# Optimization experiments

Hardware: AMD Instinct MI355X
Metric: run time of the kernel (lower is better)

The kernel has to match this reference:

```python
import math
import jax, jax.numpy as jnp
from jax import lax


D_MODEL = 1024
BATCH = 8
SEQ = 8192
DEPTH = 2

GRID_W = 64
CTX_LEN = 256
N_BRANCH = 4
BR_WIDTH = 256
MLA_HEADS = 4
MLA_NOPE = 64
MLA_ROPE = 32
MLA_V = 64
MLA_Q_LORA = 256
MLA_KV_LORA = 128
GMLP_GROUPS = 4
GMLP_CHUNK = 128
DIFF_HEADS = 4
DIFF_D = 32
DN_HEADS = 4
DN_DK = 64
DN_DV = 64
DN_CONV = 3
DN_CHUNK = 64

Q_BLOCK = 128
ROPE_BASE = 10000.0
LN_EPS = 1e-6
DEEPNORM_ALPHA = (2 * DEPTH) ** 0.25
DEEPNORM_BETA = (8 * DEPTH) ** -0.25

MLA_COLS = MLA_Q_LORA + MLA_KV_LORA + MLA_ROPE
GMLP_COLS = 2 * BR_WIDTH
DIFF_COLS = 3 * DIFF_HEADS * 2 * DIFF_D
DN_COLS = 3 * BR_WIDTH + 4 * DN_HEADS
GATE_COLS = N_BRANCH * BR_WIDTH
IN_COLS = MLA_COLS + GMLP_COLS + DIFF_COLS + DN_COLS + GATE_COLS
IN_SPLITS = [MLA_COLS, MLA_COLS + GMLP_COLS, MLA_COLS + GMLP_COLS + DIFF_COLS,
             MLA_COLS + GMLP_COLS + DIFF_COLS + DN_COLS]


def layer_norm(x):
    xf = x.astype(jnp.float32)
    mu = jnp.mean(xf, -1, keepdims=True)
    var = jnp.mean(jnp.square(xf - mu), -1, keepdims=True)
    return ((xf - mu) * lax.rsqrt(var + LN_EPS)).astype(x.dtype)


def rms_norm(x, g):
    xf = x.astype(jnp.float32)
    return (xf * lax.rsqrt(jnp.mean(xf * xf, -1, keepdims=True) + LN_EPS)).astype(x.dtype) * g


def l2_normalize(x):
    xf = x.astype(jnp.float32)
    return (xf * lax.rsqrt(jnp.sum(xf * xf, -1, keepdims=True) + LN_EPS)).astype(x.dtype)


def axial_angles(n, rot_dim):
    rows = n // GRID_W
    row = jnp.repeat(jnp.arange(rows, dtype=jnp.float32), GRID_W)
    col = jnp.tile(jnp.arange(GRID_W, dtype=jnp.float32), rows)
    axis_dim = rot_dim // 2
    inv_freq = ROPE_BASE ** (-jnp.arange(0, axis_dim, 2, dtype=jnp.float32) / axis_dim)
    return row[:, None] * inv_freq, col[:, None] * inv_freq


def rope_1d(x, ang):
    cos = jnp.cos(ang)[None, :, None, :].astype(x.dtype)
    sin = jnp.sin(ang)[None, :, None, :].astype(x.dtype)
    x1, x2 = jnp.split(x, 2, axis=-1)
    return jnp.concatenate([x1 * cos - x2 * sin, x2 * cos + x1 * sin], -1)


def rope_2d(x, angles):
    ang_row, ang_col = angles
    xr, xc = jnp.split(x, 2, axis=-1)
    return jnp.concatenate([rope_1d(xr, ang_row), rope_1d(xc, ang_col)], -1)


def sweep_query_blocks(fn, *qs):
    b, t = qs[0].shape[:2]
    nb = t // Q_BLOCK
    blocks = tuple(jnp.swapaxes(q.reshape(b, nb, Q_BLOCK, *q.shape[2:]), 0, 1) for q in qs)
    out = lax.map(lambda blk: fn(*blk), blocks)
    return jnp.swapaxes(out, 0, 1).reshape(b, t, *out.shape[3:])


def softmax_probs(q, k, scale):
    s = jnp.einsum('bqhd,bkhd->bhqk', q, k).astype(jnp.float32) * scale
    return jax.nn.softmax(s, axis=-1)


def mla_project(p, q_norm, w_uq, kv_norm, w_ukv, angles):
    b, t = p.shape[:2]
    cq, ckv, kr = jnp.split(p, [MLA_Q_LORA, MLA_Q_LORA + MLA_KV_LORA], -1)
    q = (rms_norm(cq, q_norm) @ w_uq).reshape(b, t, MLA_HEADS, MLA_NOPE + MLA_ROPE)
    q_nope, q_rope = jnp.split(q, [MLA_NOPE], -1)
    kv = (rms_norm(ckv, kv_norm) @ w_ukv).reshape(b, t, MLA_HEADS, MLA_NOPE + MLA_V)
    k_nope, v = jnp.split(kv, [MLA_NOPE], -1)
    kr = kr[:, :, None, :]
    if angles is not None:
        q_rope = rope_2d(q_rope, angles)
        kr = rope_2d(kr, angles)
    q = jnp.concatenate([q_nope, q_rope], -1)
    k = jnp.concatenate([k_nope, jnp.broadcast_to(kr, (b, t, MLA_HEADS, MLA_ROPE))], -1)
    return q, k, v


def mla_branch(px, pc, angles, q_norm, w_uq, kv_norm, w_ukv, need_ctx):
    b, t = px.shape[:2]
    qx, kx, vx = mla_project(px, q_norm, w_uq, kv_norm, w_ukv, angles)
    qc, kc, vc = mla_project(pc, q_norm, w_uq, kv_norm, w_ukv, None)
    scale = (MLA_NOPE + MLA_ROPE) ** -0.5

    def attend(k, v):
        def block(qb):
            p = softmax_probs(qb, k, scale).astype(v.dtype)
            return jnp.einsum('bhqk,bkhd->bqhd', p, v)
        return block

    k_all = jnp.concatenate([kx, kc], 1)
    v_all = jnp.concatenate([vx, vc], 1)
    yx = sweep_query_blocks(attend(k_all, v_all), qx).reshape(b, t, BR_WIDTH)
    yc = sweep_query_blocks(attend(kc, vc), qc).reshape(b, pc.shape[1], BR_WIDTH) if need_ctx else None
    return yx, yc


def gmlp_branch(p, ln_g, w_s, b_s):
    b, t = p.shape[:2]
    z = jax.nn.gelu(p)
    u, v = jnp.split(z, 2, -1)
    v = layer_norm(v) * ln_g
    v = v.reshape(b, t // GMLP_CHUNK, GMLP_CHUNK, GMLP_GROUPS, BR_WIDTH // GMLP_GROUPS)
    v = jnp.einsum('gpq,bnqgc->bnpgc', w_s, v) + b_s.T[:, :, None]
    return u * v.reshape(b, t, BR_WIDTH)


def diff_project(p, angles):
    b, t = p.shape[:2]
    q, k, v = jnp.split(p, [2 * DIFF_HEADS * DIFF_D, 4 * DIFF_HEADS * DIFF_D], -1)
    q = q.reshape(b, t, DIFF_HEADS, 2, DIFF_D)
    k = k.reshape(b, t, DIFF_HEADS, 2, DIFF_D)
    q1, q2, k1, k2 = q[..., 0, :], q[..., 1, :], k[..., 0, :], k[..., 1, :]
    if angles is not None:
        q1, q2, k1, k2 = (rope_2d(a, angles) for a in (q1, q2, k1, k2))
    return q1, q2, k1, k2, v.reshape(b, t, DIFF_HEADS, 2 * DIFF_D)


def diff_branch(px, pc, angles, lq1, lk1, lq2, lk2, norm_g, lam_init, need_ctx):
    b, t = px.shape[:2]
    lam = (jnp.exp(jnp.sum((lq1 * lk1).astype(jnp.float32)))
           - jnp.exp(jnp.sum((lq2 * lk2).astype(jnp.float32))) + lam_init)
    scale = DIFF_D ** -0.5
    q1x, q2x, k1x, k2x, vx = diff_project(px, angles)
    q1c, q2c, k1c, k2c, vc = diff_project(pc, None)

    def attend(k1, k2, v):
        def block(q1b, q2b):
            p = softmax_probs(q1b, k1, scale) - lam * softmax_probs(q2b, k2, scale)
            return jnp.einsum('bhqk,bkhd->bqhd', p.astype(v.dtype), v)
        return block

    def finish(o):
        return (rms_norm(o, norm_g) * (1.0 - lam_init)).reshape(o.shape[0], o.shape[1], BR_WIDTH)

    k1_all = jnp.concatenate([k1x, k1c], 1)
    k2_all = jnp.concatenate([k2x, k2c], 1)
    v_all = jnp.concatenate([vx, vc], 1)
    yx = finish(sweep_query_blocks(attend(k1_all, k2_all, v_all), q1x, q2x))
    yc = finish(sweep_query_blocks(attend(k1c, k2c, vc), q1c, q2c)) if need_ctx else None
    return yx, yc


def short_conv(x, w):
    t = x.shape[1]
    pad = DN_CONV // 2
    xp = jnp.pad(x, ((0, 0), (pad, pad), (0, 0)))
    y = xp[:, 0:t] * w[0]
    for i in range(1, DN_CONV):
        y = y + xp[:, i:i + t] * w[i]
    return y


def dn_prep(p, conv_w, a_log, dt_bias):
    b, t = p.shape[:2]
    qkv, a, bb = jnp.split(p, [3 * BR_WIDTH, 3 * BR_WIDTH + 2 * DN_HEADS], -1)
    qkv = jax.nn.silu(short_conv(qkv, conv_w))
    q, k, v = jnp.split(qkv, 3, -1)
    q = l2_normalize(q.reshape(b, t, DN_HEADS, DN_DK)) * (DN_DK ** -0.5)
    k = l2_normalize(k.reshape(b, t, DN_HEADS, DN_DK))
    v = v.reshape(b, t, DN_HEADS, DN_DV)
    a = a.reshape(b, t, 2, DN_HEADS).astype(jnp.float32)
    bb = bb.reshape(b, t, 2, DN_HEADS).astype(jnp.float32)
    g = -jnp.exp(a_log.astype(jnp.float32)) * jax.nn.softplus(a + dt_bias.astype(jnp.float32))
    beta = jax.nn.sigmoid(bb)
    return q, k, v, g, beta


def gated_delta_chunked(q, k, v, g, beta, s0):
    b, t, h, _ = q.shape
    dv = v.shape[-1]
    n = t // DN_CHUNK

    def chunked(a):
        a = a.astype(jnp.float32).reshape(b, n, DN_CHUNK, h, *a.shape[3:])
        return jnp.moveaxis(a, (1, 3), (0, 2))

    qc, kc, vc, gc, bc = chunked(q), chunked(k), chunked(v), chunked(g), chunked(beta)
    gam = jnp.cumsum(gc, -1)
    idx = jnp.arange(DN_CHUNK)
    incl = idx[:, None] >= idx[None, :]
    strict = idx[:, None] > idx[None, :]
    decay = jnp.exp(jnp.where(incl, gam[..., :, None] - gam[..., None, :], -jnp.inf))
    kb = kc * bc[..., None]
    a_mat = jnp.where(strict, jnp.einsum('nbhid,nbhjd->nbhij', kb, kc) * decay, 0.0)
    m = a_mat + jnp.eye(DN_CHUNK, dtype=jnp.float32)
    u = lax.linalg.triangular_solve(m, vc * bc[..., None], left_side=True, lower=True, unit_diagonal=True)
    w = lax.linalg.triangular_solve(m, kb * jnp.exp(gam)[..., None], left_side=True, lower=True,
                                    unit_diagonal=True)
    qk = jnp.where(incl, jnp.einsum('nbhid,nbhjd->nbhij', qc, kc) * decay, 0.0)
    q_dec = qc * jnp.exp(gam)[..., None]
    k_dec = kc * jnp.exp(gam[..., -1:] - gam)[..., None]
    last = jnp.exp(gam[..., -1])

    def step(s, xs):
        u_i, w_i, qk_i, qd_i, kd_i, last_i = xs
        v_new = u_i - jnp.einsum('bhcd,bhde->bhce', w_i, s)
        o_i = jnp.einsum('bhcd,bhde->bhce', qd_i, s) + jnp.einsum('bhij,bhje->bhie', qk_i, v_new)
        s = s * last_i[..., None, None] + jnp.einsum('bhcd,bhce->bhde', kd_i, v_new)
        return s, o_i

    s, o = lax.scan(step, s0.astype(jnp.float32), (u, w, qk, q_dec, k_dec, last))
    o = jnp.moveaxis(o, (0, 2), (1, 3)).reshape(b, t, h, dv)
    return o, s


def run_direction(q, k, v, g, beta, s0, d):
    if d == 0:
        return gated_delta_chunked(q, k, v, g[:, :, 0], beta[:, :, 0], s0)
    fl = lambda a: jnp.flip(a, 1)
    o, s = gated_delta_chunked(fl(q), fl(k), fl(v), fl(g[:, :, 1]), fl(beta[:, :, 1]), s0)
    return fl(o), s


def deltanet_branch(px, pc, conv_w, a_log, dt_bias, norm_g, need_ctx):
    b, t = px.shape[:2]
    qx, kx, vx, gx, bx = dn_prep(px, conv_w, a_log, dt_bias)
    qc, kc, vc, gcx, bcx = dn_prep(pc, conv_w, a_log, dt_bias)
    s0 = jnp.zeros((b, DN_HEADS, DN_DK, DN_DV), jnp.float32)
    oc_f, sc_f = run_direction(qc, kc, vc, gcx, bcx, s0, 0)
    oc_b, sc_b = run_direction(qc, kc, vc, gcx, bcx, s0, 1)
    ox_f, _ = run_direction(qx, kx, vx, gx, bx, sc_f, 0)
    ox_b, _ = run_direction(qx, kx, vx, gx, bx, sc_b, 1)

    def finish(o):
        return rms_norm(o.astype(px.dtype), norm_g).reshape(o.shape[0], o.shape[1], BR_WIDTH)

# ... rest of the reference not shown
```

## Files before the change

kernel.hip:

```cpp
#include <hip/hip_runtime.h>
#include <hip/hip_cooperative_groups.h>
#include <cstdio>
#include <cstdint>
namespace cg = cooperative_groups;
#ifndef EXP_ATTN2
#define EXP_ATTN2 0
#endif
#ifndef EXP_SCAN2
#define EXP_SCAN2 0
#endif
#ifndef EXP_DNL2
#define EXP_DNL2 0
#endif
#ifndef EXP_SYNC
#define EXP_SYNC 0
#endif
#ifndef EXP_WIN2
#define EXP_WIN2 0
#endif

__device__ __forceinline__ int otid() { int t = (int)threadIdx.x; asm volatile("" : "+v"(t)); return t; }
__device__ __forceinline__ int ogrid() { int t = (int)gridDim.x; asm volatile("" : "+s"(t)); return t; }
__device__ __forceinline__ int obid() { int t = (int)blockIdx.x; asm volatile("" : "+s"(t)); return t; }
namespace pg8 {
#define PG8_LAS __attribute__((address_space(3)))
typedef unsigned short bf16_t;
typedef short bf16x8 __attribute__((ext_vector_type(8)));
typedef float f32x4 __attribute__((ext_vector_type(4)));
typedef unsigned u32x4 __attribute__((ext_vector_type(4)));
constexpr int BM = 256, BK = 64, HALF = 128, HTB = HALF * BK * 2  , STAGE_BYTES = 8 * HTB, NXCD = 8, WGM = 8;

__host__ __device__ __forceinline__ int lds_byte(int r, int c) { const int st = (r >> 4) * 2 + (c >> 5), rr = r & 15, cc = c & 31, ob = rr * 64 + cc * 2; return st * 1024 + (ob ^ (((ob >> 9) & 1) << 5)); }
__host__ __device__ __forceinline__ void stage_rc(int b, int& R, int& C) { const int st = b / 1024, sb = b % 1024, swz = sb ^ (((sb >> 9) & 1) << 5); R = (st >> 1) * 16 + swz / 64; C = (st & 1) * 32 + (swz % 64) / 2; }
__host__ __device__ __forceinline__ int perm32(int rho) { const int n = rho >> 4, i = rho & 15; return 8 * (i >> 2) + 4 * n + (i & 3); }

struct Unit { int pm, pn; };
struct Gemm { const bf16_t* A; const bf16_t* Bt; int M, N, K; };

struct StaticOrder {
    int nM, nN, nwg, G, c;
    __host__ __device__ void init(int M, int N, int G_, int c_) { nM = M / BM; nN = N / BM; nwg = nM * nN; G = G_; c = c_; }
    __host__ __device__ bool next(int i, Unit& u) const {
        const long L = (long)i * G + c; if (L >= nwg) return false;
        int wgid = (int)L; { const int q = nwg / NXCD, r = nwg % NXCD, xcd = wgid % NXCD, off = wgid / NXCD; wgid = (xcd < r ? xcd * (q + 1) : r * (q + 1) + (xcd - r) * q) + off; }
// ... 427 lines not shown
struct EpiOut {
    static constexpr bool PERM = true, AFTER_DRAIN = false;
    const GAS float* xsrc; const GAS float* csrc; GAS float* xdst; GAS float* cdst; const GAS float* mod; int hf;
    __device__ __forceinline__ void operator()(const f32x4 (&acc)[2][2][4][2], const Unit& u, int wr, int wc, int fr, int fq) const {
        { const int t_ = otid(); wr = t_ >> 8; wc = (t_ >> 6) & 3; fr = t_ & 15; fq = (t_ >> 4) & 3; }
        const int row0 = u.pm * 256 + wr * 64 + fr, col0 = u.pn * 256 + wc * 32 + 8 * fq;
#pragma unroll
        for (int ai = 0; ai < 2; ++ai)
#pragma unroll
            for (int m = 0; m < 4; ++m) { const int r = row0 + ai * 128 + m * 16; const RowInfo ri = row_info(hf, r);
                const size_t ro = ri.isctx ? ((size_t)ri.b * CL + ri.t) * DM : ((size_t)ri.b * SEQ + ri.t) * DM;
                const GAS float* xs = (ri.isctx ? csrc : xsrc) + ro; GAS float* xd = (ri.isctx ? cdst : xdst) + ro;
                const GAS float* gt = mod + (size_t)(ri.isctx ? 8 : ri.b) * 3072 + 2048;
#pragma unroll
                for (int bj = 0; bj < 2; ++bj)
#pragma unroll
                    for (int n = 0; n < 2; ++n) { const int cc = col0 + bj * 128 + 4 * n;
                        const f32x4 xv = *(const GAS f32x4*)(xs + cc), g = *(const GAS f32x4*)(gt + cc);
                        const f32x4 z = xv * DN_ALPHA + g * acc[ai][bj][m][n];
                        *(GAS f32x4*)(xd + cc) = z; } }
    }
};

__device__ __forceinline__ void phase_prep_rows(const LAS Params& P, int l, int hf) {
    const int lane = otid() & 63, gw = obid() * 8 + (otid() >> 6), gs = ogrid() * 8;
    const GAS bf16_t* PA = (const GAS bf16_t*)(P.ws + WS_PA); GAS bf16_t* PC = (GAS bf16_t*)(P.ws + WS_PC); const GAS bf16_t* PD = (const GAS bf16_t*)(P.ws + WS_PD);
    GAS bf16_t* CQN = (GAS bf16_t*)(P.ws + WS_CQN); GAS bf16_t* CKVN = (GAS bf16_t*)(P.ws + WS_CKVN); GAS bf16_t* KR = (GAS bf16_t*)(P.ws + WS_KR);
    GAS bf16_t* DQ = (GAS bf16_t*)(P.ws + WS_DQ); GAS bf16_t* DK = (GAS bf16_t*)(P.ws + WS_DK); GAS bf16_t* DV = (GAS bf16_t*)(P.ws + WS_DV);
    GAS float* GG = (GAS float*)(P.ws + WS_GB); GAS float* BETA = (GAS float*)(P.ws + WS_GB_BETA);
    const GAS float* RC_ = (const GAS float*)(P.ws + WS_ROPE); const GAS float* RS_ = RC_ + SEQ * 16;
    for (int r = gw; r < RH; r += gs) {
        const RowInfo ri = row_info(hf, r);
        const GAS bf16_t* pa = PA + (size_t)r * 512;
        { const u32x2 w = *(const GAS u32x2*)(pa + 4 * lane); const float a0 = lo2f(w.x), a1 = hi2f(w.x), a2 = lo2f(w.y), a3 = hi2f(w.y);
          const float rs = rsqrtf(wsum(a0 * a0 + a1 * a1 + a2 * a2 + a3 * a3, lane) * (1.0f / 256.0f) + LN_EPS);
          const f32x4 g = *(const GAS f32x4*)(P.in[I_QNORM] + l * 256 + 4 * lane);
          u32x2 o; o.x = pk2(a0 * rs * g[0], a1 * rs * g[1]); o.y = pk2(a2 * rs * g[2], a3 * rs * g[3]);
          *(GAS u32x2*)(CQN + (size_t)r * 256 + 4 * lane) = o; }
        { const unsigned w = *(const GAS unsigned*)(pa + 256 + 2 * lane); const float a0 = lo2f(w), a1 = hi2f(w);
          const float rs = rsqrtf(wsum(a0 * a0 + a1 * a1, lane) * (1.0f / 128.0f) + LN_EPS);
          const float g0 = P.in[I_KVNORM][l * 128 + 2 * lane], g1 = P.in[I_KVNORM][l * 128 + 2 * lane + 1];
          *(GAS unsigned*)(CKVN + (size_t)r * 128 + 2 * lane) = pk2(a0 * rs * g0, a1 * rs * g1); }
        { const int d = lane & 31; float v = bf2f(pa[384 + d]); const float ot = shx(v, lane, 8);
          if (!ri.isctx) { const int ti = (d >> 4) * 8 + (d & 7); const float cs = RC_[ri.t * 16 + ti], sn = RS_[ri.t * 16 + ti];
              v = (d & 8) ? v * cs + ot * sn : v * cs - ot * sn; }
          if (lane < 32) KR[(size_t)r * 32 + d] = f2bf(v); }
        if (!ri.isctx) { GAS bf16_t* pk = PC + (size_t)r * 768 + 256 + 4 * lane; const u32x2 w = *(const GAS u32x2*)pk;
            float a[4] = {lo2f(w.x), hi2f(w.x), lo2f(w.y), hi2f(w.y)}; float o[4];
            const int d0 = (4 * lane) & 31;
#pragma unroll
            for (int e = 0; e < 4; ++e) { const float ot = shx(a[e], lane, 2); const int d = d0 + e, ti = (d >> 4) * 8 + (d & 7);
                const float cs = RC_[ri.t * 16 + ti], sn = RS_[ri.t * 16 + ti]; o[e] = (d & 8) ? a[e] * cs + ot * sn : a[e] * cs - ot * sn; }
            u32x2 ow; ow.x = pk2(o[0], o[1]); ow.y = pk2(o[2], o[3]); *(GAS u32x2*)pk = ow; }
        { const int seqlen = ri.isctx ? CL : SEQ; const bool hasp = ri.t > 0, hasn = ri.t < seqlen - 1;
          const GAS bf16_t* pd = PD + (size_t)r * 768; const GAS float* cw = P.in[I_CONVW] + (size_t)l * 3 * 768;
#pragma unroll
          for (int sec = 0; sec < 3; ++sec) { const int cb = sec * 256 + 4 * lane;
              const u32x2 wc = *(const GAS u32x2*)(pd + cb); u32x2 wp = (u32x2){0u, 0u}, wn = (u32x2){0u, 0u};
              if (hasp) wp = *(const GAS u32x2*)(pd - 768 + cb); if (hasn) wn = *(const GAS u32x2*)(pd + 768 + cb);
              const f32x4 w0 = *(const GAS f32x4*)(cw + cb), w1 = *(const GAS f32x4*)(cw + 768 + cb), w2 = *(const GAS f32x4*)(cw + 1536 + cb);
              float y[4];
              y[0] = lo2f(wp.x) * w0[0] + lo2f(wc.x) * w1[0] + lo2f(wn.x) * w2[0]; y[1] = hi2f(wp.x) * w0[1] + hi2f(wc.x) * w1[1] + hi2f(wn.x) * w2[1];
              y[2] = lo2f(wp.y) * w0[2] + lo2f(wc.y) * w1[2] + lo2f(wn.y) * w2[2]; y[3] = hi2f(wp.y) * w0[3] + hi2f(wc.y) * w1[3] + hi2f(wn.y) * w2[3];
#pragma unroll
              for (int e = 0; e < 4; ++e) y[e] = siluf(y[e]);
              if (sec < 2) { const float ss = gsum16(y[0] * y[0] + y[1] * y[1] + y[2] * y[2] + y[3] * y[3], lane); float sc = rsqrtf(ss + LN_EPS); if (sec == 0) sc *= 0.125f;
#pragma unroll
                  for (int e = 0; e < 4; ++e) y[e] *= sc; }
              u32x2 o; o.x = pk2(y[0], y[1]); o.y = pk2(y[2], y[3]);
              GAS bf16_t* dst = sec == 0 ? DQ : (sec == 1 ? DK : DV); *(GAS u32x2*)(dst + (size_t)r * 256 + 4 * lane) = o; }
// ... 191 lines not shown
    constexpr int DQK = DIFF ? 32 : 96, NKS = DQK / 16, KP = DQK + 8, VP = 72;
    constexpr int KBUF = 64 * KP * 2, VBUF = 64 * VP * 2, BUF = KBUF + VBUF;
    const int tid = otid(), lane = tid & 63, wid = tid >> 6, r32 = lane & 31, hh = lane >> 5;
    const float scale = (DIFF ? 0.17677669529663687f : 0.10206207261596575f) * LOG2E;
    const GAS bf16_t* PC = (const GAS bf16_t*)(P.ws + WS_PC); const GAS bf16_t* Qm = (const GAS bf16_t*)(P.ws + WS_Q); const GAS bf16_t* KV = (const GAS bf16_t*)(P.ws + WS_KV); const GAS bf16_t* KR = (const GAS bf16_t*)(P.ws + WS_KR);
    const GAS float* RC_ = (const GAS float*)(P.ws + WS_ROPE); const GAS float* RS_ = RC_ + SEQ * 16;
    bf16x8 qf[NKS];
    { const int qrow = r0 + 32 * wid + r32; const int tq = tq0 + 32 * wid + r32;
      const GAS bf16_t* qp = DIFF ? PC + (size_t)qrow * 768 + (head * 2 + map) * 32 : Qm + (size_t)qrow * 512 + head * 96;
#pragma unroll
      for (int ks = 0; ks < NKS; ++ks) { const u32x4 w = *(const GAS u32x4*)(qp + 16 * ks + 8 * hh);
          float v[8] = {lo2f(w.x), hi2f(w.x), lo2f(w.y), hi2f(w.y), lo2f(w.z), hi2f(w.z), lo2f(w.w), hi2f(w.w)};
          if (ks >= NKS - 2) { const int half = ks - (NKS - 2);
#pragma unroll
              for (int j = 0; j < 8; ++j) { const float ot = shx(v[j], lane, 32);
                  if (!isctx) { const float cs = RC_[tq * 16 + half * 8 + j], sn = RS_[tq * 16 + half * 8 + j]; v[j] = hh ? v[j] * cs + ot * sn : v[j] * cs - ot * sn; } } }
          union { u32x4 u; bf16x8 b; } t; t.u.x = pk2(v[0] * scale, v[1] * scale); t.u.y = pk2(v[2] * scale, v[3] * scale); t.u.z = pk2(v[4] * scale, v[5] * scale); t.u.w = pk2(v[6] * scale, v[7] * scale);
          qf[ks] = t.b; } }
    O[0] = (f32x16)(0.f); O[1] = (f32x16)(0.f);
    float mrun = 0.f, lrun = 0.f;
    bf16x8 kone = (bf16x8)(0), qneg = (bf16x8)(0); if (hh == 0) kone[0] = (short)0x3f80;
    const int kt0 = isctx ? 128 : 0, kt1 = 132;
    u32x4 kregA[2], vregA, kregB[2], vregB;
    const GAS bf16_t* pk0; const GAS bf16_t* pk1; const GAS bf16_t* pv; int ik0, ik1, iv; int lk0, lk1, lv;
    const int ka0 = DIFF ? ((tid & 255) >> 2) : (tid / 12), kc0 = DIFF ? (tid & 3) : (tid % 12), ka1 = ((tid & 255) + 512) / 12, kc1 = ((tid & 255) + 512) % 12, va = tid >> 3, vc = tid & 7;
    const bool has0 = DIFF ? (tid < 256) : true, has1 = DIFF ? false : (tid + 512 < 768);
#define ATT_REBASE(kt_) do { const size_t rb_ = (kt_) < 128 ? (size_t)(bl * SEQ + (kt_) * 64) : (size_t)(RX + bl * CL + ((kt_) - 128) * 64); \
        if constexpr (DIFF) { pk0 = PC + (rb_ + ka0) * 768 + 256 + (head * 2 + map) * 32 + 8 * kc0; ik0 = 64 * 768; pk1 = pk0; ik1 = 0; pv = PC + (rb_ + va) * 768 + 512 + head * 64 + 8 * vc; iv = 64 * 768; } \
        else { if (kc0 < 8) { pk0 = KV + (rb_ + ka0) * 512 + head * 128 + 8 * kc0; ik0 = 64 * 512; } else { pk0 = KR + (rb_ + ka0) * 32 + 8 * (kc0 - 8); ik0 = 64 * 32; } \
               if (kc1 < 8) { pk1 = KV + (rb_ + ka1) * 512 + head * 128 + 8 * kc1; ik1 = 64 * 512; } else { pk1 = KR + (rb_ + ka1) * 32 + 8 * (kc1 - 8); ik1 = 64 * 32; } \
               pv = KV + (rb_ + va) * 512 + head * 128 + 64 + 8 * vc; iv = 64 * 512; } } while (0)
#define ATT_GLOAD(kt_, kreg, vreg) do { if ((kt_) == 128) ATT_REBASE(128); \
        kreg[0] = *(const GAS u32x4*)pk0; if constexpr (!DIFF) kreg[1] = *(const GAS u32x4*)pk1; vreg = *(const GAS u32x4*)pv; if ((kt_) + 1 < kt1) { pk0 += ik0; pk1 += ik1; pv += iv; } } while (0)
#define ATT_LSTORE(buf_, kreg, vreg) do { LAS bf16_t* b_ = (LAS bf16_t*)(lds + (buf_) * BUF); \
        if (has0) *(LAS u32x4*)(b_ + lk0) = kreg[0]; if (has1) *(LAS u32x4*)(b_ + lk1) = kreg[1]; *(LAS u32x4*)(b_ + lv) = vreg; } while (0)
    lk0 = ka0 * KP + 8 * kc0; lk1 = ka1 * KP + 8 * kc1; lv = KBUF / 2 + va * VP + 8 * vc;
    ATT_REBASE(kt0);
    ATT_GLOAD(kt0, kregA, vregA); ATT_GLOAD(kt0 + 1, kregB, vregB);
#define ATT_BODY(kt, buf, kreg, vreg) do { \
        ATT_LSTORE(buf, kreg, vreg); \
        __syncthreads(); \
        ATT_GLOAD(kt + 2, kreg, vreg); \
        const LAS bf16_t* Kb = (const LAS bf16_t*)(lds + buf * BUF); const LAS bf16_t* Vb = (const LAS bf16_t*)(lds + buf * BUF + KBUF); \
        f32x16 st[2]; \
        bf16x8 kfr[2][NKS]; \
        _Pragma("unroll") \
        for (int j2 = 0; j2 < 2; ++j2) \
        _Pragma("unroll") \
            for (int ks = 0; ks < NKS; ++ks) kfr[j2][ks] = *(const LAS bf16x8*)(Kb + (32 * j2 + r32) * KP + 16 * ks + 8 * hh); \
        _Pragma("unroll") \
        for (int j2 = 0; j2 < 2; ++j2) { st[j2] = (f32x16)(0.f); \
        _Pragma("unroll") \
            for (int ks = 0; ks < NKS; ++ks) st[j2] = __builtin_amdgcn_mfma_f32_32x32x16_bf16(kfr[j2][ks], qf[ks], st[j2], 0, 0, 0); \
            st[j2] = __builtin_amdgcn_mfma_f32_32x32x16_bf16(kone, qneg, st[j2], 0, 0, 0); } \
        s16x4 vfr[2][2][2][2];                             \
        _Pragma("unroll") \
        for (int j2 = 0; j2 < 2; ++j2) \
        _Pragma("unroll") \
            for (int s = 0; s < 2; ++s) { const int kb = 32 * j2 + 16 * s + 4 * hh + ((lane & 15) >> 2); \
        _Pragma("unroll") \
                for (int dt = 0; dt < 2; ++dt) { const int dcol = 32 * dt + 16 * ((lane >> 4) & 1) + 4 * (lane & 3); \
                    vfr[j2][s][dt][0] = tr_read(Vb + kb * VP + dcol); vfr[j2][s][dt][1] = tr_read(Vb + (kb + 8) * VP + dcol); } } \
        float mx = fmaxf(st[0][0], st[1][0]); \
        _Pragma("unroll") \
        for (int i = 1; i < 16; ++i) { mx = fmaxf(mx, st[0][i]); mx = fmaxf(mx, st[1][i]); } \
        mx = fmaxf(mx, shx(mx, lane, 32));                                          \
        const bool first = kt == kt0; \
        if (first || __builtin_amdgcn_ballot_w64(mx > 8.0f) != 0ull) {              \
            const float want = mrun + (first ? mx : fmaxf(mx, 0.f)); const float mnew = bf2f(f2bf(want)); const float up = mnew - mrun, alpha = __builtin_amdgcn_exp2f(-up); \
            mrun = mnew; lrun *= alpha; O[0] *= alpha; O[1] *= alpha; st[0] -= up; st[1] -= up; if (hh == 0) qneg[0] = (short)f2bf(-mnew); \
        } \
        float ps0 = 0.f, ps1 = 0.f, ps2 = 0.f, ps3 = 0.f; \
        _Pragma("unroll") \
        for (int j2 = 0; j2 < 2; ++j2) \
        _Pragma("unroll") \
            for (int i = 0; i < 16; i += 4) { const float p0 = __builtin_amdgcn_exp2f(st[j2][i]), p1 = __builtin_amdgcn_exp2f(st[j2][i + 1]), p2 = __builtin_amdgcn_exp2f(st[j2][i + 2]), p3 = __builtin_amdgcn_exp2f(st[j2][i + 3]); \
                st[j2][i] = p0; st[j2][i + 1] = p1; st[j2][i + 2] = p2; st[j2][i + 3] = p3; ps0 += p0; ps1 += p1; ps2 += p2; ps3 += p3; } \
        lrun += (ps0 + ps1) + (ps2 + ps3); \
        _Pragma("unroll") \
        for (int j2 = 0; j2 < 2; ++j2) \
        _Pragma("unroll") \
            for (int s = 0; s < 2; ++s) { union { u32x4 u; bf16x8 b; } pf; \
                pf.u.x = cvt_pk_bf16(st[j2][8 * s], st[j2][8 * s + 1]); pf.u.y = cvt_pk_bf16(st[j2][8 * s + 2], st[j2][8 * s + 3]); pf.u.z = cvt_pk_bf16(st[j2][8 * s + 4], st[j2][8 * s + 5]); pf.u.w = cvt_pk_bf16(st[j2][8 * s + 6], st[j2][8 * s + 7]); \
        _Pragma("unroll") \
                for (int dt = 0; dt < 2; ++dt) { const s16x4 a0 = vfr[j2][s][dt][0], a1 = vfr[j2][s][dt][1]; \
                    bf16x8 af; af[0] = a0[0]; af[1] = a0[1]; af[2] = a0[2]; af[3] = a0[3]; af[4] = a1[0]; af[5] = a1[1]; af[6] = a1[2]; af[7] = a1[3]; \
                    O[dt] = __builtin_amdgcn_mfma_f32_32x32x16_bf16(af, pf.b, O[dt], 0, 0, 0); } } \
    } while (0)
    for (int kt2 = kt0; kt2 < kt1; kt2 += 2) { ATT_BODY(kt2, 0, kregA, vregA); ATT_BODY((kt2 + 1), 1, kregB, vregB); }
#undef ATT_BODY
    const float lt = lrun + shx(lrun, lane, 32); const float inv = 1.0f / lt;
    O[0] *= inv; O[1] *= inv;
    __syncthreads();
#undef ATT_REBASE
#undef ATT_GLOAD
#undef ATT_LSTORE
}

__device__ __forceinline__ void attn_unit(const LAS Params& P, LAS unsigned char* lds, int l, int hf, int kind, int bl, int head, int qb, bool isctx) {
    const int lane = otid() & 63, wid = otid() >> 6, r32 = lane & 31, hh = lane >> 5;
    const int r0 = isctx ? RX + bl * CL : bl * SEQ + qb * 256; const int tq0 = qb * 256;
    const GAS bf16_t* PG = (const GAS bf16_t*)(P.ws + WS_PG);
    const size_t row = (size_t)(r0 + 32 * wid + r32);
    if (kind == 0) {
        f32x16 O[2]; attn_pass<false>(P, lds, bl, head, 0, r0, isctx, tq0, O);
        GAS bf16_t* Y0 = (GAS bf16_t*)(P.ws + WS_Y);
#pragma unroll
        for (int dt = 0; dt < 2; ++dt)
#pragma unroll
            for (int rg = 0; rg < 4; ++rg) { const int d0 = 32 * dt + 8 * rg + 4 * hh; const u32x2 gw = *(const GAS u32x2*)(PG + row * 1024 + head * 64 + d0);
                u32x2 o; o.x = pk2(O[dt][4 * rg] * siluf(lo2f(gw.x)), O[dt][4 * rg + 1] * siluf(hi2f(gw.x))); o.y = pk2(O[dt][4 * rg + 2] * siluf(lo2f(gw.y)), O[dt][4 * rg + 3] * siluf(hi2f(gw.y)));
                *(GAS u32x2*)(Y0 + row * 256 + head * 64 + d0) = o; }
    } else {
        const float lam_init = 0.8f - 0.6f * __expf(-0.3f * (float)l);
        float d1 = 0.f, d2 = 0.f; if (lane < 32) { d1 = P.in[I_LQ1][l * 32 + lane] * P.in[I_LK1][l * 32 + lane]; d2 = P.in[I_LQ2][l * 32 + lane] * P.in[I_LK2][l * 32 + lane]; }
        const float lam = __expf(wsum(d1, lane)) - __expf(wsum(d2, lane)) + lam_init;
        f32x16 O1[2], O2[2];
        attn_pass<true>(P, lds, bl, head, 0, r0, isctx, tq0, O1);
        attn_pass<true>(P, lds, bl, head, 1, r0, isctx, tq0, O2);
        float ss = 0.f;
#pragma unroll
        for (int dt = 0; dt < 2; ++dt)
#pragma unroll
            for (int i = 0; i < 16; ++i) { const float o = O1[dt][i] - lam * O2[dt][i]; O1[dt][i] = o; ss += o * o; }
        ss += shx(ss, lane, 32);
        const float rs = rsqrtf(ss * (1.0f / 64.0f) + LN_EPS) * (1.0f - lam_init);
        GAS bf16_t* Y2 = (GAS bf16_t*)(P.ws + WS_Y) + (size_t)2 * RH * 256;
#pragma unroll
        for (int dt = 0; dt < 2; ++dt)
#pragma unroll
            for (int rg = 0; rg < 4; ++rg) { const int d0 = 32 * dt + 8 * rg + 4 * hh; const u32x2 gw = *(const GAS u32x2*)(PG + row * 1024 + 512 + head * 64 + d0);
                const f32x4 ng = *(const GAS f32x4*)(P.in[I_DNORM] + l * 64 + d0);
                u32x2 o; o.x = pk2(O1[dt][4 * rg] * rs * ng[0] * siluf(lo2f(gw.x)), O1[dt][4 * rg + 1] * rs * ng[1] * siluf(hi2f(gw.x)));
                o.y = pk2(O1[dt][4 * rg + 2] * rs * ng[2] * siluf(lo2f(gw.y)), O1[dt][4 * rg + 3] * rs * ng[3] * siluf(hi2f(gw.y)));
                *(GAS u32x2*)(Y2 + row * 256 + head * 64 + d0) = o; }
    }
}

__device__ __forceinline__ void phase_attn(const LAS Params& P, LAS unsigned char* lds, int l, int hf, bool need_ctx, GAS unsigned* ctr, bool do_scan = true) {
    if (do_scan && obid() < 32) dn_scan_wg(P, lds, obid());
#if EXP_SCAN2
    if (obid() < 32) { __syncthreads(); dn_scan_wg(P, lds, obid()); }
#endif
    const int q0 = obid() & 7;
    const int nper = 128 + (need_ctx ? 4 : 0);
    LAS int* su = (LAS int*)(lds + LDS_BYTES - 64);
    for (int dq = 0; dq < 8; ++dq) { const int q = (q0 + dq) & 7;
        for (;;) {
            __syncthreads();
            if (otid() == 0) su[0] = (int)atomicAdd((unsigned*)(ctr + q * 16), 1u);
            __syncthreads();
            const int v = su[0];
            if (v >= nper) break;
            if (v < 128) { const int g = q + 8 * (v >> 5), kind = g < 16 ? 1 : 0, w = g & 15; attn_unit(P, lds, l, hf, kind, w >> 2, w & 3, v & 31, false); }
            else { const int g = q + 8 * (v - 128), kind = g < 16 ? 1 : 0, w = g & 15; attn_unit(P, lds, l, hf, kind, w >> 2, w & 3, 0, true); }
        } }
}

__device__ __forceinline__ void phase_dn_finish(const LAS Params& P, int l, int nrows) {
    const int lane = otid() & 63, gw = obid() * 8 + (otid() >> 6), gs = ogrid() * 8;
    const GAS bf16_t* OF = (const GAS bf16_t*)(P.ws + WS_OF); const GAS bf16_t* OB = (const GAS bf16_t*)(P.ws + WS_OB); const GAS bf16_t* PG = (const GAS bf16_t*)(P.ws + WS_PG);
    GAS bf16_t* Y3 = (GAS bf16_t*)(P.ws + WS_Y) + (size_t)3 * RH * 256;
    for (int r = gw; r < nrows; r += gs) {
        const u32x2 a = *(const GAS u32x2*)(OF + (size_t)r * 256 + 4 * lane), b = *(const GAS u32x2*)(OB + (size_t)r * 256 + 4 * lane), gw4 = *(const GAS u32x2*)(PG + (size_t)r * 1024 + 768 + 4 * lane);
        float o[4] = {lo2f(a.x) + lo2f(b.x), hi2f(a.x) + hi2f(b.x), lo2f(a.y) + lo2f(b.y), hi2f(a.y) + hi2f(b.y)};
        const float rs = rsqrtf(gsum16(o[0] * o[0] + o[1] * o[1] + o[2] * o[2] + o[3] * o[3], lane) * (1.0f / 64.0f) + LN_EPS);
        const f32x4 ng = *(const GAS f32x4*)(P.in[I_DNNORM] + l * 64 + ((4 * lane) & 63));
        u32x2 w; w.x = pk2(o[0] * rs * ng[0] * siluf(lo2f(gw4.x)), o[1] * rs * ng[1] * siluf(hi2f(gw4.x))); w.y = pk2(o[2] * rs * ng[2] * siluf(lo2f(gw4.y)), o[3] * rs * ng[3] * siluf(hi2f(gw4.y)));
        *(GAS u32x2*)(Y3 + (size_t)r * 256 + 4 * lane) = w;
    }
}

__device__ __forceinline__ void phase_ln_out(const LAS Params& P, int l, int hf, int nrows) {
// ... 67 lines not shown
            asm volatile("s_waitcnt vmcnt(0)" ::: "memory");
            const unsigned og = xb_add(&bar[XB_TOP], 1u);
            const unsigned tg = og / nx;
            if (og + 1u == (tg + 1u) * nx) xb_add(&bar[XB_TOPGEN], 1u);
            else XB_SPIN(xb_ld(&bar[XB_TOPGEN]) == tg, bar);
            __builtin_amdgcn_fence(__ATOMIC_ACQUIRE, "agent");
            xb_add(&bar[XB_XGEN(b.x)], 1u);
            asm volatile("s_waitcnt vmcnt(0)" ::: "memory");
        } else {
            XB_SPIN(xb_ld(&bar[XB_XGEN(b.x)]) == gen, bar);
            __builtin_amdgcn_fence(__ATOMIC_ACQUIRE, "agent");
            asm volatile("s_waitcnt vmcnt(0)" ::: "memory");
        }
    }
    __syncthreads();
}

constexpr int CW_BAR = 8192;
__device__ __forceinline__ void grid_bar(const LAS Params& P, LAS unsigned char* lds) {
    XcdBarrier b; b.bar = (unsigned*)(P.ws + WS_CTR) + CW_BAR; b.x = xb_xcc_id(); b.st = (volatile LAS unsigned*)(lds + LDS_BYTES - 32);
    xcd_barrier(b);
}
__global__ void __launch_bounds__(NTH, 2) fwd_megakernel(HostParams Pk) {
    extern __shared__ __attribute__((aligned(16))) unsigned char lds_raw[];
    LAS unsigned char* lds0 = (LAS unsigned char*)lds_raw;
    cg::grid_group grid = cg::this_grid();
    LAS Params* PL = (LAS Params*)(lds0 + LDS_BYTES - 512);
    if (threadIdx.x < sizeof(Params) / 8) ((LAS unsigned long long*)PL)[threadIdx.x] = ((const GAS unsigned long long*)&Pk)[threadIdx.x];
    __syncthreads();
    const LAS Params& P0 = *PL;
    if (threadIdx.x < 2) ((volatile LAS unsigned*)(lds0 + LDS_BYTES - 32))[threadIdx.x] = 0u;
    __syncthreads();
    (void)xcd_barrier_post((unsigned*)(P0.ws + WS_CTR) + CW_BAR, (volatile LAS unsigned*)(lds0 + LDS_BYTES - 32));
    phase0(P0, lds0);
    grid.sync();
#pragma unroll 1
    for (int it = 0; it < 2 * NLAYER; ++it) {
        int l = it >> 1, hf = it & 1; asm volatile("" : "+s"(l), "+s"(hf));
        LAS unsigned char* lds = lds0; asm volatile("" : "+s"(lds));
        const LAS Params& P = *(LAS Params*)(lds + LDS_BYTES - 512);
        const bool need_ctx = l < NLAYER - 1;
        {
            phase_h(P, l, hf);
            grid_bar(P, lds);
#if EXP_SYNC
            for (int q = 0; q < 10; ++q) grid_bar(P, lds);
#endif
            { Gemm g{(const bf16_t*)(P.ws + WS_H), (const bf16_t*)(P.ws + WS_WIN) + (size_t)l * NIN * 1024, RH, NIN, 1024}; StaticOrder S; S.init(RH, NIN, ogrid(), obid()); EpiWin E{P.ws};
              pg8::gemm_phase<EpiWin, StaticOrder, true, true>(lds, g, S, E);
#if EXP_WIN2
              __syncthreads(); pg8::gemm_phase<EpiWin, StaticOrder, true, true>(lds, g, S, E);
#endif
 }
            grid_bar(P, lds);
            phase_prep_rows(P, l, hf);
            phase_gmlp(P, l, hf, lds, need_ctx);
            grid_bar(P, lds);
            { Gemm g{(const bf16_t*)(P.ws + WS_CQN), (const bf16_t*)(P.ws + WS_WUQ) + (size_t)l * 512 * 256, RH, 512, 256}; StaticOrder S; S.init(RH, 512, ogrid(), obid()); EpiPlain E{(GAS bf16_t*)(P.ws + WS_Q), 512};
              pg8::gemm_phase<EpiPlain, StaticOrder, true, true>(lds, g, S, E); }
            { Gemm g{(const bf16_t*)(P.ws + WS_CKVN), (const bf16_t*)(P.ws + WS_WUKV) + (size_t)l * 512 * 128, RH, 512, 128}; StaticOrder S; S.init(RH, 512, ogrid(), obid()); EpiPlain E{(GAS bf16_t*)(P.ws + WS_KV), 512};
              pg8::gemm_phase<EpiPlain, StaticOrder, true, true>(lds, g, S, E); }
            __syncthreads();
            phase_dn_local(P, hf, lds);
#if EXP_DNL2
            __syncthreads(); phase_dn_local(P, hf, lds);
#endif
            grid_bar(P, lds);
            phase_attn(P, lds, l, hf, need_ctx, (GAS unsigned*)(P.ws + WS_CTR) + (l * 2 + hf) * 512);
            grid_bar(P, lds);
#if EXP_ATTN2
            phase_attn(P, lds, l, hf, need_ctx, (GAS unsigned*)(P.ws + WS_CTR) + (l * 2 + hf) * 512 + 256, false);
            grid_bar(P, lds);
#endif
            const int mrows = need_ctx ? RH : RX;
            phase_dn_finish(P, l, mrows);
#pragma unroll 1
            for (int i = 0; i < 4; ++i) {
                { Gemm g{(const bf16_t*)(P.ws + WS_Y) + (size_t)i * RH * 256, (const bf16_t*)(P.ws + WS_WBR) + ((size_t)l * 4 + i) * 1024 * 256, mrows, 1024, 256}; StaticOrder S; S.init(mrows, 1024, ogrid(), obid());
                  EpiPlain E{(GAS bf16_t*)(P.ws + WS_BI), 1024};
                  pg8::gemm_phase<EpiPlain, StaticOrder, true, true>(lds, g, S, E); }
                grid_bar(P, lds);
                { Gemm g{(const bf16_t*)(P.ws + WS_H), (const bf16_t*)(P.ws + WS_WG) + ((size_t)l * 4 + i) * 1024 * 1024, mrows, 1024, 1024}; StaticOrder S; S.init(mrows, 1024, ogrid(), obid());
                  EpiGate E{(const GAS bf16_t*)(P.ws + WS_BI), (GAS bf16_t*)(P.ws + WS_ACC), i == 0 ? 1 : 0};
                  pg8::gemm_phase<EpiGate, StaticOrder, true, true>(lds, g, S, E); }
                grid_bar(P, lds);
            }
            { Gemm g{(const bf16_t*)(P.ws + WS_ACC), (const bf16_t*)(P.ws + WS_WOUT) + (size_t)l * 1024 * 1024, mrows, 1024, 1024}; StaticOrder S; S.init(mrows, 1024, ogrid(), obid());
              EpiOut E{l == 0 ? P.in[I_X] : P.out, l == 0 ? P.in[I_CTX] : (const GAS float*)(P.ws + WS_CTX1), P.out, (GAS float*)(P.ws + WS_CTX1), (const GAS float*)(P.ws + WS_MOD) + (size_t)l * 9 * 3072, hf};
              pg8::gemm_phase<EpiOut, StaticOrder, true, true>(lds, g, S, E); }
            grid_bar(P, lds);
            phase_ln_out(P, l, hf, mrows);
        }
    }
}

extern "C" void kernel_launch(void* const* d_in, const int* in_sizes, int n_in, void* d_out, int out_size, void* d_ws, size_t ws_size, hipStream_t stream) {
    static int grid_blocks = 0;
    if (!grid_blocks) {
// ... 17 lines not shown
```

Measured before the change: 11.25 ms.

## Ping-pong attention waves so half compute while half load K/V tiles

Splits the attention inner loop into a score/fragment-load stage and a softmax/PV stage. The two halves of the workgroup's waves run these stages offset from each other, with extra barriers, so memory and LDS traffic overlap with MFMA work. K/V addressing switches from 64-bit pointers to 32-bit byte offsets from a single base, to relieve register pressure. Thread id is now rebuilt from the hardware wave id through an LDS table, and the epilogue's coordinates are computed after the attention passes to shorten live ranges. It also adds a debug-only EXP_ROWS2 duplicate-phase experiment. The schedule adds barriers and assumes the LDS table slot does not collide with other LDS use.

After: 11.17 ms. About the same (-0.8%).

```diff
diff --git a/kernel.hip b/kernel.hip
--- a/kernel.hip
+++ b/kernel.hip
@@ -18,8 +18,19 @@
 #ifndef EXP_WIN2
 #define EXP_WIN2 0
 #endif
-
-__device__ __forceinline__ int otid() { int t = (int)threadIdx.x; asm volatile("" : "+v"(t)); return t; }
+#ifndef EXP_ROWS2
+#define EXP_ROWS2 0
+#endif
+
+extern __shared__ __attribute__((aligned(16))) unsigned char lds_raw[];
+constexpr int LDS_WIDTAB = 140 * 1024 - 1024;
+__device__ __forceinline__ int otid() {
+    const unsigned hw = __builtin_amdgcn_s_getreg((5 << 11) | 4) & 63u;
+    int w = ((const __attribute__((address_space(3))) int*)lds_raw)[LDS_WIDTAB / 4 + hw];
+    w = __builtin_amdgcn_readfirstlane(w);
+    unsigned z = 0u; asm volatile("" : "+v"(z));
+    int t = (w << 6) | (int)__builtin_amdgcn_mbcnt_hi(~0u, __builtin_amdgcn_mbcnt_lo(~0u, z));
+    asm volatile("" : "+v"(t)); return t; }
 __device__ __forceinline__ int ogrid() { int t = (int)gridDim.x; asm volatile("" : "+s"(t)); return t; }
 __device__ __forceinline__ int obid() { int t = (int)blockIdx.x; asm volatile("" : "+s"(t)); return t; }
 namespace pg8 {
@@ -493,7 +504,7 @@
     }
 };
 
-__device__ __forceinline__ void phase_prep_rows(const LAS Params& P, int l, int hf) {
+__device__ __forceinline__ void phase_prep_rows(const LAS Params& P, int l, int hf, bool do_rope = true) {
     const int lane = otid() & 63, gw = obid() * 8 + (otid() >> 6), gs = ogrid() * 8;
     const GAS bf16_t* PA = (const GAS bf16_t*)(P.ws + WS_PA); GAS bf16_t* PC = (GAS bf16_t*)(P.ws + WS_PC); const GAS bf16_t* PD = (const GAS bf16_t*)(P.ws + WS_PD);
     GAS bf16_t* CQN = (GAS bf16_t*)(P.ws + WS_CQN); GAS bf16_t* CKVN = (GAS bf16_t*)(P.ws + WS_CKVN); GAS bf16_t* KR = (GAS bf16_t*)(P.ws + WS_KR);
@@ -516,7 +527,7 @@
           if (!ri.isctx) { const int ti = (d >> 4) * 8 + (d & 7); const float cs = RC_[ri.t * 16 + ti], sn = RS_[ri.t * 16 + ti];
               v = (d & 8) ? v * cs + ot * sn : v * cs - ot * sn; }
           if (lane < 32) KR[(size_t)r * 32 + d] = f2bf(v); }
-        if (!ri.isctx) { GAS bf16_t* pk = PC + (size_t)r * 768 + 256 + 4 * lane; const u32x2 w = *(const GAS u32x2*)pk;
+        if (!ri.isctx && do_rope) { GAS bf16_t* pk = PC + (size_t)r * 768 + 256 + 4 * lane; const u32x2 w = *(const GAS u32x2*)pk;
             float a[4] = {lo2f(w.x), hi2f(w.x), lo2f(w.y), hi2f(w.y)}; float o[4];
             const int d0 = (4 * lane) & 31;
 #pragma unroll
@@ -754,38 +765,33 @@
     bf16x8 kone = (bf16x8)(0), qneg = (bf16x8)(0); if (hh == 0) kone[0] = (short)0x3f80;
     const int kt0 = isctx ? 128 : 0, kt1 = 132;
     u32x4 kregA[2], vregA, kregB[2], vregB;
-    const GAS bf16_t* pk0; const GAS bf16_t* pk1; const GAS bf16_t* pv; int ik0, ik1, iv; int lk0, lk1, lv;
+    const GAS unsigned char* gbase = DIFF ? (const GAS unsigned char*)PC : (const GAS unsigned char*)KV;
+    unsigned ok0, ok1, ov, ik0, ik1, iv; int lk0, lk1, lv;
     const int ka0 = DIFF ? ((tid & 255) >> 2) : (tid / 12), kc0 = DIFF ? (tid & 3) : (tid % 12), ka1 = ((tid & 255) + 512) / 12, kc1 = ((tid & 255) + 512) % 12, va = tid >> 3, vc = tid & 7;
     const bool has0 = DIFF ? (tid < 256) : true, has1 = DIFF ? false : (tid + 512 < 768);
-#define ATT_REBASE(kt_) do { const size_t rb_ = (kt_) < 128 ? (size_t)(bl * SEQ + (kt_) * 64) : (size_t)(RX + bl * CL + ((kt_) - 128) * 64); \
-        if constexpr (DIFF) { pk0 = PC + (rb_ + ka0) * 768 + 256 + (head * 2 + map) * 32 + 8 * kc0; ik0 = 64 * 768; pk1 = pk0; ik1 = 0; pv = PC + (rb_ + va) * 768 + 512 + head * 64 + 8 * vc; iv = 64 * 768; } \
-        else { if (kc0 < 8) { pk0 = KV + (rb_ + ka0) * 512 + head * 128 + 8 * kc0; ik0 = 64 * 512; } else { pk0 = KR + (rb_ + ka0) * 32 + 8 * (kc0 - 8); ik0 = 64 * 32; } \
-               if (kc1 < 8) { pk1 = KV + (rb_ + ka1) * 512 + head * 128 + 8 * kc1; ik1 = 64 * 512; } else { pk1 = KR + (rb_ + ka1) * 32 + 8 * (kc1 - 8); ik1 = 64 * 32; } \
-               pv = KV + (rb_ + va) * 512 + head * 128 + 64 + 8 * vc; iv = 64 * 512; } } while (0)
+    constexpr unsigned KR_REL = (unsigned)(WS_KR - WS_KV);
+#define ATT_REBASE(kt_) do { const unsigned rb_ = (kt_) < 128 ? (unsigned)(bl * SEQ + (kt_) * 64) : (unsigned)(RX + bl * CL + ((kt_) - 128) * 64); \
+        if constexpr (DIFF) { ok0 = ((rb_ + ka0) * 768 + 256 + (head * 2 + map) * 32 + 8 * kc0) * 2; ik0 = 64 * 768 * 2; ok1 = ok0; ik1 = 0; ov = ((rb_ + va) * 768 + 512 + head * 64 + 8 * vc) * 2; iv = 64 * 768 * 2; } \
+        else { if (kc0 < 8) { ok0 = ((rb_ + ka0) * 512 + head * 128 + 8 * kc0) * 2; ik0 = 64 * 512 * 2; } else { ok0 = KR_REL + ((rb_ + ka0) * 32 + 8 * (kc0 - 8)) * 2; ik0 = 64 * 32 * 2; } \
+               if (kc1 < 8) { ok1 = ((rb_ + ka1) * 512 + head * 128 + 8 * kc1) * 2; ik1 = 64 * 512 * 2; } else { ok1 = KR_REL + ((rb_ + ka1) * 32 + 8 * (kc1 - 8)) * 2; ik1 = 64 * 32 * 2; } \
+               ov = ((rb_ + va) * 512 + head * 128 + 64 + 8 * vc) * 2; iv = 64 * 512 * 2; } } while (0)
 #define ATT_GLOAD(kt_, kreg, vreg) do { if ((kt_) == 128) ATT_REBASE(128); \
-        kreg[0] = *(const GAS u32x4*)pk0; if constexpr (!DIFF) kreg[1] = *(const GAS u32x4*)pk1; vreg = *(const GAS u32x4*)pv; if ((kt_) + 1 < kt1) { pk0 += ik0; pk1 += ik1; pv += iv; } } while (0)
+        kreg[0] = *(const GAS u32x4*)(gbase + ok0); if constexpr (!DIFF) kreg[1] = *(const GAS u32x4*)(gbase + ok1); vreg = *(const GAS u32x4*)(gbase + ov); if ((kt_) + 1 < kt1) { ok0 += ik0; ok1 += ik1; ov += iv; } } while (0)
 #define ATT_LSTORE(buf_, kreg, vreg) do { LAS bf16_t* b_ = (LAS bf16_t*)(lds + (buf_) * BUF); \
         if (has0) *(LAS u32x4*)(b_ + lk0) = kreg[0]; if (has1) *(LAS u32x4*)(b_ + lk1) = kreg[1]; *(LAS u32x4*)(b_ + lv) = vreg; } while (0)
     lk0 = ka0 * KP + 8 * kc0; lk1 = ka1 * KP + 8 * kc1; lv = KBUF / 2 + va * VP + 8 * vc;
     ATT_REBASE(kt0);
     ATT_GLOAD(kt0, kregA, vregA); ATT_GLOAD(kt0 + 1, kregB, vregB);
-#define ATT_BODY(kt, buf, kreg, vreg) do { \
-        ATT_LSTORE(buf, kreg, vreg); \
-        __syncthreads(); \
-        ATT_GLOAD(kt + 2, kreg, vreg); \
+    f32x16 st[2]; s16x4 vfr[2][2][2][2];
+#define ATT_X(buf) do { \
         const LAS bf16_t* Kb = (const LAS bf16_t*)(lds + buf * BUF); const LAS bf16_t* Vb = (const LAS bf16_t*)(lds + buf * BUF + KBUF); \
-        f32x16 st[2]; \
-        bf16x8 kfr[2][NKS]; \
         _Pragma("unroll") \
-        for (int j2 = 0; j2 < 2; ++j2) \
-        _Pragma("unroll") \
-            for (int ks = 0; ks < NKS; ++ks) kfr[j2][ks] = *(const LAS bf16x8*)(Kb + (32 * j2 + r32) * KP + 16 * ks + 8 * hh); \
-        _Pragma("unroll") \
-        for (int j2 = 0; j2 < 2; ++j2) { st[j2] = (f32x16)(0.f); \
-        _Pragma("unroll") \
-            for (int ks = 0; ks < NKS; ++ks) st[j2] = __builtin_amdgcn_mfma_f32_32x32x16_bf16(kfr[j2][ks], qf[ks], st[j2], 0, 0, 0); \
+        for (int j2 = 0; j2 < 2; ++j2) { bf16x8 kfr[NKS]; \
+            _Pragma("unroll") for (int ks = 0; ks < NKS; ++ks) kfr[ks] = *(const LAS bf16x8*)(Kb + (32 * j2 + r32) * KP + 16 * ks + 8 * hh); \
+            _Pragma("unroll") for (int ks = 0; ks < NKS; ++ks) asm volatile("" : "+v"(kfr[ks])); \
+            st[j2] = (f32x16)(0.f); \
+            _Pragma("unroll") for (int ks = 0; ks < NKS; ++ks) st[j2] = __builtin_amdgcn_mfma_f32_32x32x16_bf16(kfr[ks], qf[ks], st[j2], 0, 0, 0); \
             st[j2] = __builtin_amdgcn_mfma_f32_32x32x16_bf16(kone, qneg, st[j2], 0, 0, 0); } \
-        s16x4 vfr[2][2][2][2];                             \
         _Pragma("unroll") \
         for (int j2 = 0; j2 < 2; ++j2) \
         _Pragma("unroll") \
@@ -793,6 +799,8 @@
         _Pragma("unroll") \
                 for (int dt = 0; dt < 2; ++dt) { const int dcol = 32 * dt + 16 * ((lane >> 4) & 1) + 4 * (lane & 3); \
                     vfr[j2][s][dt][0] = tr_read(Vb + kb * VP + dcol); vfr[j2][s][dt][1] = tr_read(Vb + (kb + 8) * VP + dcol); } } \
+    } while (0)
+#define ATT_Y(kt) do { \
         float mx = fmaxf(st[0][0], st[1][0]); \
         _Pragma("unroll") \
         for (int i = 1; i < 16; ++i) { mx = fmaxf(mx, st[0][i]); mx = fmaxf(mx, st[1][i]); } \
@@ -819,8 +827,24 @@
                     bf16x8 af; af[0] = a0[0]; af[1] = a0[1]; af[2] = a0[2]; af[3] = a0[3]; af[4] = a1[0]; af[5] = a1[1]; af[6] = a1[2]; af[7] = a1[3]; \
                     O[dt] = __builtin_amdgcn_mfma_f32_32x32x16_bf16(af, pf.b, O[dt], 0, 0, 0); } } \
     } while (0)
-    for (int kt2 = kt0; kt2 < kt1; kt2 += 2) { ATT_BODY(kt2, 0, kregA, vregA); ATT_BODY((kt2 + 1), 1, kregB, vregB); }
-#undef ATT_BODY
+    ATT_LSTORE(0, kregA, vregA); ATT_GLOAD(kt0 + 2, kregA, vregA);
+    if (__builtin_amdgcn_readfirstlane(wid >> 2) == 0) {
+        __syncthreads(); ATT_X(0); __syncthreads(); ATT_Y(kt0);
+        for (int kt2 = kt0 + 1; kt2 + 1 < kt1; kt2 += 2) {
+            ATT_LSTORE(1, kregB, vregB); ATT_GLOAD(kt2 + 2, kregB, vregB); __syncthreads(); ATT_X(1); __syncthreads(); ATT_Y(kt2);
+            ATT_LSTORE(0, kregA, vregA); ATT_GLOAD(kt2 + 3, kregA, vregA); __syncthreads(); ATT_X(0); __syncthreads(); ATT_Y(kt2 + 1); }
+        ATT_LSTORE(1, kregB, vregB); ATT_GLOAD(kt1 + 1, kregB, vregB); __syncthreads(); ATT_X(1); __syncthreads(); ATT_Y(kt1 - 1);
+        __syncthreads();
+    } else {
+        __syncthreads();
+        for (int kt2 = kt0; kt2 + 2 < kt1; kt2 += 2) {
+            __syncthreads(); ATT_X(0); ATT_LSTORE(1, kregB, vregB); ATT_GLOAD(kt2 + 3, kregB, vregB); __syncthreads(); ATT_Y(kt2);
+            __syncthreads(); ATT_X(1); ATT_LSTORE(0, kregA, vregA); ATT_GLOAD(kt2 + 4, kregA, vregA); __syncthreads(); ATT_Y(kt2 + 1); }
+        __syncthreads(); ATT_X(0); ATT_LSTORE(1, kregB, vregB); ATT_GLOAD(kt1 + 1, kregB, vregB); __syncthreads(); ATT_Y(kt1 - 2);
+        __syncthreads(); ATT_X(1); __syncthreads(); ATT_Y(kt1 - 1);
+    }
+#undef ATT_X
+#undef ATT_Y
     const float lt = lrun + shx(lrun, lane, 32); const float inv = 1.0f / lt;
     O[0] *= inv; O[1] *= inv;
     __syncthreads();
@@ -830,12 +854,11 @@
 }
 
 __device__ __forceinline__ void attn_unit(const LAS Params& P, LAS unsigned char* lds, int l, int hf, int kind, int bl, int head, int qb, bool isctx) {
-    const int lane = otid() & 63, wid = otid() >> 6, r32 = lane & 31, hh = lane >> 5;
     const int r0 = isctx ? RX + bl * CL : bl * SEQ + qb * 256; const int tq0 = qb * 256;
-    const GAS bf16_t* PG = (const GAS bf16_t*)(P.ws + WS_PG);
-    const size_t row = (size_t)(r0 + 32 * wid + r32);
+#define ATT_EPI_COORDS asm volatile("" ::: "memory"); const int lane = otid() & 63, wid = otid() >> 6, r32 = lane & 31, hh = lane >> 5; const GAS bf16_t* PG = (const GAS bf16_t*)(P.ws + WS_PG); const size_t row = (size_t)(r0 + 32 * wid + r32);
     if (kind == 0) {
         f32x16 O[2]; attn_pass<false>(P, lds, bl, head, 0, r0, isctx, tq0, O);
+        ATT_EPI_COORDS
         GAS bf16_t* Y0 = (GAS bf16_t*)(P.ws + WS_Y);
 #pragma unroll
         for (int dt = 0; dt < 2; ++dt)
@@ -844,12 +867,14 @@
                 u32x2 o; o.x = pk2(O[dt][4 * rg] * siluf(lo2f(gw.x)), O[dt][4 * rg + 1] * siluf(hi2f(gw.x))); o.y = pk2(O[dt][4 * rg + 2] * siluf(lo2f(gw.y)), O[dt][4 * rg + 3] * siluf(hi2f(gw.y)));
                 *(GAS u32x2*)(Y0 + row * 256 + head * 64 + d0) = o; }
     } else {
-        const float lam_init = 0.8f - 0.6f * __expf(-0.3f * (float)l);
+        f32x16 O1[2], O2[2];
+        int lq = l; asm volatile("" : "+s"(lq));
+        const float lam_init = 0.8f - 0.6f * __expf(-0.3f * (float)lq);
+        attn_pass<true>(P, lds, bl, head, 0, r0, isctx, tq0, O1);
+        attn_pass<true>(P, lds, bl, head, 1, r0, isctx, tq0, O2);
+        ATT_EPI_COORDS
         float d1 = 0.f, d2 = 0.f; if (lane < 32) { d1 = P.in[I_LQ1][l * 32 + lane] * P.in[I_LK1][l * 32 + lane]; d2 = P.in[I_LQ2][l * 32 + lane] * P.in[I_LK2][l * 32 + lane]; }
         const float lam = __expf(wsum(d1, lane)) - __expf(wsum(d2, lane)) + lam_init;
-        f32x16 O1[2], O2[2];
-        attn_pass<true>(P, lds, bl, head, 0, r0, isctx, tq0, O1);
-        attn_pass<true>(P, lds, bl, head, 1, r0, isctx, tq0, O2);
         float ss = 0.f;
 #pragma unroll
         for (int dt = 0; dt < 2; ++dt)
@@ -869,7 +894,8 @@
     }
 }
 
-__device__ __forceinline__ void phase_attn(const LAS Params& P, LAS unsigned char* lds, int l, int hf, bool need_ctx, GAS unsigned* ctr, bool do_scan = true) {
+#undef ATT_EPI_COORDS
+__device__ __forceinline__ void phase_attn(const LAS Params& P, LAS unsigned char* lds, int l, int hf, bool need_ctx, int ctr_off, bool do_scan = true) {
     if (do_scan && obid() < 32) dn_scan_wg(P, lds, obid());
 #if EXP_SCAN2
     if (obid() < 32) { __syncthreads(); dn_scan_wg(P, lds, obid()); }
@@ -880,7 +906,8 @@
     for (int dq = 0; dq < 8; ++dq) { const int q = (q0 + dq) & 7;
         for (;;) {
             __syncthreads();
-            if (otid() == 0) su[0] = (int)atomicAdd((unsigned*)(ctr + q * 16), 1u);
+            if (otid() == 0) { const unsigned long long cb = (unsigned long long)(GAS unsigned*)(P.ws + WS_CTR); const unsigned lo_ = __builtin_amdgcn_readfirstlane((unsigned)cb), hi_ = __builtin_amdgcn_readfirstlane((unsigned)(cb >> 32));
+                unsigned* cp = (unsigned*)(((unsigned long long)hi_ << 32) | lo_) + ctr_off + q * 16; su[0] = (int)atomicAdd(cp, 1u); }
             __syncthreads();
             const int v = su[0];
             if (v >= nper) break;
@@ -994,8 +1021,9 @@
     xcd_barrier(b);
 }
 __global__ void __launch_bounds__(NTH, 2) fwd_megakernel(HostParams Pk) {
-    extern __shared__ __attribute__((aligned(16))) unsigned char lds_raw[];
     LAS unsigned char* lds0 = (LAS unsigned char*)lds_raw;
+    { const unsigned hw = __builtin_amdgcn_s_getreg((5 << 11) | 4) & 63u; if ((threadIdx.x & 63) == 0) ((LAS int*)lds0)[LDS_WIDTAB / 4 + hw] = (int)(threadIdx.x >> 6); }
+    __syncthreads();
     cg::grid_group grid = cg::this_grid();
     LAS Params* PL = (LAS Params*)(lds0 + LDS_BYTES - 512);
     if (threadIdx.x < sizeof(Params) / 8) ((LAS unsigned long long*)PL)[threadIdx.x] = ((const GAS unsigned long long*)&Pk)[threadIdx.x];
@@ -1027,6 +1055,11 @@
             grid_bar(P, lds);
             phase_prep_rows(P, l, hf);
             phase_gmlp(P, l, hf, lds, need_ctx);
+#if EXP_ROWS2
+            phase_prep_rows(P, l, hf, false);
+            phase_gmlp(P, l, hf, lds, need_ctx);
+            phase_h(P, l, hf);
+#endif
             grid_bar(P, lds);
             { Gemm g{(const bf16_t*)(P.ws + WS_CQN), (const bf16_t*)(P.ws + WS_WUQ) + (size_t)l * 512 * 256, RH, 512, 256}; StaticOrder S; S.init(RH, 512, ogrid(), obid()); EpiPlain E{(GAS bf16_t*)(P.ws + WS_Q), 512};
               pg8::gemm_phase<EpiPlain, StaticOrder, true, true>(lds, g, S, E); }
@@ -1038,14 +1071,17 @@
             __syncthreads(); phase_dn_local(P, hf, lds);
 #endif
             grid_bar(P, lds);
-            phase_attn(P, lds, l, hf, need_ctx, (GAS unsigned*)(P.ws + WS_CTR) + (l * 2 + hf) * 512);
+            phase_attn(P, lds, l, hf, need_ctx, (l * 2 + hf) * 512);
             grid_bar(P, lds);
 #if EXP_ATTN2
-            phase_attn(P, lds, l, hf, need_ctx, (GAS unsigned*)(P.ws + WS_CTR) + (l * 2 + hf) * 512 + 256, false);
+            phase_attn(P, lds, l, hf, need_ctx, (l * 2 + hf) * 512 + 256, false);
             grid_bar(P, lds);
 #endif
             const int mrows = need_ctx ? RH : RX;
             phase_dn_finish(P, l, mrows);
+#if EXP_ROWS2
+            phase_dn_finish(P, l, mrows);
+#endif
 #pragma unroll 1
             for (int i = 0; i < 4; ++i) {
                 { Gemm g{(const bf16_t*)(P.ws + WS_Y) + (size_t)i * RH * 256, (const bf16_t*)(P.ws + WS_WBR) + ((size_t)l * 4 + i) * 1024 * 256, mrows, 1024, 256}; StaticOrder S; S.init(mrows, 1024, ogrid(), obid());
```
